# Kernel optimization log

Hardware: AMD Instinct MI355X
Metric: run time of the kernel (lower is better)

Reference implementation:

```python
import jax, jax.numpy as jnp
from jax import lax
import numpy as np

D_MODEL = 1024
BATCH = 2
SEQ = 8192
DEPTH = 1

M_HEADS = 4
M_HEAD_DIM = D_MODEL // M_HEADS
M_WIDTH = M_HEADS * M_HEAD_DIM
M_CONV = 4
M_CHUNK = 128
R_HEAD_DIM = 64
R_WIDTH = D_MODEL
R_HEADS = R_WIDTH // R_HEAD_DIM
R_DECAY_RANK = 64
R_AAA_RANK = 64
R_GATE_RANK = 128
R_GN_EPS = 64e-5
D_FF = 128 * ((8 * D_MODEL // 3 + 127) // 128)
LN_EPS = 1e-5
ALPHA = (2 * DEPTH) ** 0.25
BETA = (8 * DEPTH) ** -0.25
R_COLS = 3 * R_WIDTH + R_DECAY_RANK + R_AAA_RANK + R_GATE_RANK
W_IN_SPLITS = (M_WIDTH, M_WIDTH, M_WIDTH, M_WIDTH, M_HEADS, M_HEADS, R_COLS, D_MODEL, D_MODEL)
W_IN_COLS = 4 * M_WIDTH + 2 * M_HEADS + R_COLS + 2 * D_MODEL
R_SPLITS = (R_WIDTH, R_WIDTH, R_WIDTH, R_DECAY_RANK, R_AAA_RANK, R_GATE_RANK)


def _offsets(sizes):
    return [int(o) for o in np.cumsum(np.asarray(sizes))[:-1]]


def layer_norm(x, g, b, eps=LN_EPS):
    xf = x.astype(jnp.float32)
    mu = jnp.mean(xf, axis=-1, keepdims=True)
    var = jnp.mean(jnp.square(xf - mu), axis=-1, keepdims=True)
    return ((xf - mu) * lax.rsqrt(var + eps) * g + b).astype(x.dtype)


def swiglu(x, w_gate, w_up, w_down):
    return (jax.nn.silu(x @ w_gate) * (x @ w_up)) @ w_down


def causal_dwconv(x, w, b):
    k_w = w.shape[0]
    t = x.shape[1]
    xp = jnp.pad(x, ((0, 0), (k_w - 1, 0), (0, 0)))
    out = b
    for j in range(k_w):
        out = out + xp[:, j:j + t] * w[j]
    return out


def mlstm_chunkwise(q, k, v, i_pre, log_f):
    bsz, nh, t, dh = q.shape
    nc = t // M_CHUNK
    q = q.reshape(bsz, nh, nc, M_CHUNK, dh) * dh ** -0.5
    k = k.reshape(bsz, nh, nc, M_CHUNK, dh)
    v = v.reshape(bsz, nh, nc, M_CHUNK, dh)
    i_pre = i_pre.reshape(bsz, nh, nc, M_CHUNK)
    b = jnp.cumsum(log_f.reshape(bsz, nh, nc, M_CHUNK), axis=-1)
    g = b[..., -1]
    a = g[..., None] - b + i_pre
    m_loc = jnp.max(a, axis=-1)
    wa = jnp.exp(a - m_loc[..., None])
    c_loc = jnp.einsum('bhcs,bhcsk,bhcsv->bhckv', wa, k, v)
    n_loc = jnp.einsum('bhcs,bhcsk->bhck', wa, k)

    def step(carry, xs):
        c_st, n_st, m_st = carry
        g_c, m_c, cc, nn = xs
        m_new = jnp.maximum(g_c + m_st, m_c)
        s_old = jnp.exp(g_c + m_st - m_new)
        s_new = jnp.exp(m_c - m_new)
        c_next = s_old[..., None, None] * c_st + s_new[..., None, None] * cc
        n_next = s_old[..., None] * n_st + s_new[..., None] * nn
        return (c_next, n_next, m_new), (c_st, n_st, m_st)

    init = (jnp.zeros((bsz, nh, dh, dh), q.dtype), jnp.zeros((bsz, nh, dh), q.dtype),
            jnp.zeros((bsz, nh), q.dtype))
    xs = (jnp.moveaxis(g, 2, 0), jnp.moveaxis(m_loc, 2, 0), jnp.moveaxis(c_loc, 2, 0),
          jnp.moveaxis(n_loc, 2, 0))
    _, (c_prev, n_prev, m_prev) = lax.scan(step, init, xs)
    c_prev = jnp.moveaxis(c_prev, 0, 2)
    n_prev = jnp.moveaxis(n_prev, 0, 2)
    m_prev = jnp.moveaxis(m_prev, 0, 2)

    causal = jnp.tril(jnp.ones((M_CHUNK, M_CHUNK), dtype=bool))
    d_log = b[..., :, None] - b[..., None, :] + i_pre[..., None, :]
    d_log = jnp.where(causal, d_log, -jnp.inf)
    inter = b + m_prev[..., None]
    m_t = jnp.maximum(jnp.max(d_log, axis=-1), inter)
    s = jnp.einsum('bhctd,bhcsd->bhcts', q, k) * jnp.exp(d_log - m_t[..., None])
    s_inter = jnp.exp(inter - m_t)
    num = (jnp.einsum('bhcts,bhcsv->bhctv', s, v)
           + s_inter[..., None] * jnp.einsum('bhctk,bhckv->bhctv', q, c_prev))
    den = jnp.sum(s, axis=-1) + s_inter * jnp.einsum('bhctk,bhck->bhct', q, n_prev)
    h = num / jnp.maximum(jnp.abs(den), jnp.exp(-m_t))[..., None]
    return h.reshape(bsz, nh, t, dh)


def rwkv7_recurrence(r, w, k, v, a, b):
    bsz, _, nh, n = r.shape

    def step(st, xs):
        r_t, w_t, k_t, v_t, a_t, b_t = xs
        sa = jnp.einsum('bhvk,bhk->bhv', st, a_t)
        st = st * w_t[:, :, None, :] + sa[..., None] * b_t[:, :, None, :] + v_t[..., None] * k_t[:, :, None, :]
        return st, jnp.einsum('bhvk,bhk->bhv', st, r_t)

    xs = tuple(jnp.moveaxis(z, 1, 0) for z in (r, w, k, v, a, b))
    _, y = lax.scan(step, jnp.zeros((bsz, nh, n, n), r.dtype), xs)
    return jnp.moveaxis(y, 0, 1)


def token_mixer(h, w_in, m_conv_w, m_conv_b, m_i_bias, m_f_bias, m_norm_g, r_mu, r_w0, r_w2,
                r_a0, r_a2, r_g2, r_k_k, r_k_a, r_r_k, r_gn_g, r_gn_b, w_branch_a, w_branch_b, w_out):
    bsz, t, _ = h.shape
    f32 = jnp.float32
    p = h @ w_in
    mq, mk, mv, mo, mi, mf, rc, gate_a, gate_b = jnp.split(p, _offsets(W_IN_SPLITS), axis=-1)

    qk = jax.nn.silu(causal_dwconv(jnp.concatenate([mq, mk], axis=-1), m_conv_w, m_conv_b))
    mq, mk = jnp.split(qk, 2, axis=-1)

    def mheads(z):
        return z.reshape(bsz, t, M_HEADS, M_HEAD_DIM).transpose(0, 2, 1, 3).astype(f32)

    i_pre = (mi + m_i_bias).astype(f32).transpose(0, 2, 1)
    log_f = jax.nn.log_sigmoid((mf + m_f_bias).astype(f32)).transpose(0, 2, 1)
    hm = mlstm_chunkwise(mheads(mq), mheads(mk), mheads(mv), i_pre, log_f)
    mu = jnp.mean(hm, axis=-1, keepdims=True)
    var = jnp.mean(jnp.square(hm - mu), axis=-1, keepdims=True)
    hm = ((hm - mu) * lax.rsqrt(var + LN_EPS)).transpose(0, 2, 1, 3).reshape(bsz, t, M_WIDTH).astype(h.dtype)
    hm = hm * m_norm_g * jax.nn.sigmoid(mo)
    y_a = hm @ w_branch_a

    rc_prev = jnp.pad(rc, ((0, 0), (1, 0), (0, 0)))[:, :-1]
    rc = rc + (rc_prev - rc) * r_mu
    rr, rk, rv, wd, ad, gd = jnp.split(rc, _offsets(R_SPLITS), axis=-1)
    w_log = -jax.nn.softplus(-(r_w0 + jnp.tanh(wd) @ r_w2)) - 0.5
    decay = jnp.exp(-jnp.exp(w_log.astype(f32)))
    a = jax.nn.sigmoid(r_a0 + ad @ r_a2)
    g = jax.nn.sigmoid(gd) @ r_g2

    def rheads(z):
        return z.reshape(bsz, t, R_HEADS, R_HEAD_DIM).astype(f32)

    kk = rheads(rk * r_k_k)
    kk = kk / jnp.maximum(jnp.sqrt(jnp.sum(jnp.square(kk), axis=-1, keepdims=True)), 1e-12)
    rk = rk * (1 + (a - 1) * r_k_a)
    r_h, k_h, v_h, a_h = rheads(rr), rheads(rk), rheads(rv), rheads(a)
    yr = rwkv7_recurrence(r_h, rheads(decay), k_h, v_h, -kk, kk * a_h)
    mu = jnp.mean(yr, axis=-1, keepdims=True)
    var = jnp.mean(jnp.square(yr - mu), axis=-1, keepdims=True)
    yr = ((yr - mu) * lax.rsqrt(var + R_GN_EPS)).reshape(bsz, t, R_WIDTH) * r_gn_g + r_gn_b
    bonus = jnp.sum(r_h * k_h * r_r_k, axis=-1, keepdims=True) * v_h
    yr = (yr + bonus.reshape(bsz, t, R_WIDTH)).astype(h.dtype) * g
    y_b = yr @ w_branch_b

    merged = jax.nn.sigmoid(gate_a) * y_a + jax.nn.sigmoid(gate_b) * y_b
    return merged @ w_out


def setup_inputs(seed: int = 0) -> dict:
    key = jax.random.key(seed)
    ks = iter(jax.random.split(key, 48))
    d = D_MODEL

    def nrm(shape, std):
        return jax.random.normal(next(ks), (DEPTH,) + shape, jnp.float32) * std

    x = jax.random.normal(next(ks), (BATCH, SEQ, d), jnp.float32)
    ffn1_w_gate = nrm((d, D_FF), d ** -0.5)
    ffn1_w_up = nrm((d, D_FF), BETA * d ** -0.5)
    ffn1_w_down = nrm((D_FF, d), BETA * D_FF ** -0.5)
    ln1_g = 1.0 + nrm((d,), 0.02)
    ln1_b = nrm((d,), 0.02)
    col_scale = np.ones((W_IN_COLS,), np.float32)
    mv0 = 2 * M_WIDTH
    col_scale[mv0:mv0 + M_WIDTH] = BETA
    rv0 = 4 * M_WIDTH + 2 * M_HEADS + 2 * R_WIDTH
    col_scale[rv0:rv0 + R_WIDTH] = BETA
    w_in = nrm((d, W_IN_COLS), d ** -0.5) * jnp.asarray(col_scale)
    m_conv_w = nrm((M_CONV, 2 * M_WIDTH), M_CONV ** -0.5)
    m_conv_b = nrm((2 * M_WIDTH,), 0.02)
    m_i_bias = nrm((M_HEADS,), 0.1)
    m_f_bias = jnp.linspace(3.0, 6.0, M_HEADS, dtype=jnp.float32) + nrm((M_HEADS,), 0.1)
    m_norm_g = 1.0 + nrm((M_WIDTH,), 0.02)
    r_mu = jax.random.uniform(next(ks), (DEPTH, R_COLS), jnp.float32, 0.2, 0.8)
    ramp = jnp.arange(R_WIDTH, dtype=jnp.float32) / (R_WIDTH - 1)
    r_w0 = -6.0 + 5.0 * ramp ** 0.85 + nrm((R_WIDTH,), 0.1)
    r_w2 = nrm((R_DECAY_RANK, R_WIDTH), 0.1 * R_DECAY_RANK ** -0.5)
    r_a0 = nrm((R_WIDTH,), 0.1)
    r_a2 = nrm((R_AAA_RANK, R_WIDTH), 0.1 * R_AAA_RANK ** -0.5)
    r_g2 = nrm((R_GATE_RANK, R_WIDTH), R_GATE_RANK ** -0.5)
    r_k_k = 0.85 + nrm((R_WIDTH,), 0.02)
    r_k_a = 1.0 + nrm((R_WIDTH,), 0.02)
    r_r_k = nrm((R_HEADS, R_HEAD_DIM), 0.1)
    r_gn_g = 1.0 + nrm((R_WIDTH,), 0.02)
    r_gn_b = nrm((R_WIDTH,), 0.02)
    w_branch_a = nrm((M_WIDTH, d), BETA * M_WIDTH ** -0.5)
    w_branch_b = nrm((R_WIDTH, d), BETA * R_WIDTH ** -0.5)
    w_out = nrm((d, d), BETA * d ** -0.5)
    ln2_g = 1.0 + nrm((d,), 0.02)
    ln2_b = nrm((d,), 0.02)
    ffn2_w_gate = nrm((d, D_FF), d ** -0.5)
    ffn2_w_up = nrm((d, D_FF), BETA * d ** -0.5)
    ffn2_w_down = nrm((D_FF, d), BETA * D_FF ** -0.5)
    ln3_g = 1.0 + nrm((d,), 0.02)
    ln3_b = nrm((d,), 0.02)
    return {'x': x, 'ffn1_w_gate': ffn1_w_gate, 'ffn1_w_up': ffn1_w_up, 'ffn1_w_down': ffn1_w_down,
            'ln1_g': ln1_g, 'ln1_b': ln1_b, 'w_in': w_in, 'm_conv_w': m_conv_w, 'm_conv_b': m_conv_b,
            'm_i_bias': m_i_bias, 'm_f_bias': m_f_bias, 'm_norm_g': m_norm_g, 'r_mu': r_mu, 'r_w0': r_w0,
            'r_w2': r_w2, 'r_a0': r_a0, 'r_a2': r_a2, 'r_g2': r_g2, 'r_k_k': r_k_k, 'r_k_a': r_k_a,
            'r_r_k': r_r_k, 'r_gn_g': r_gn_g, 'r_gn_b': r_gn_b, 'w_branch_a': w_branch_a,
            'w_branch_b': w_branch_b, 'w_out': w_out, 'ln2_g': ln2_g, 'ln2_b': ln2_b,
            'ffn2_w_gate': ffn2_w_gate, 'ffn2_w_up': ffn2_w_up, 'ffn2_w_down': ffn2_w_down,
            'ln3_g': ln3_g, 'ln3_b': ln3_b}


def reference(x, ffn1_w_gate, ffn1_w_up, ffn1_w_down, ln1_g, ln1_b, w_in, m_conv_w, m_conv_b,
              m_i_bias, m_f_bias, m_norm_g, r_mu, r_w0, r_w2, r_a0, r_a2, r_g2, r_k_k, r_k_a, r_r_k,
              r_gn_g, r_gn_b, w_branch_a, w_branch_b, w_out, ln2_g, ln2_b, ffn2_w_gate, ffn2_w_up,
              ffn2_w_down, ln3_g, ln3_b):
    for l in range(DEPTH):
        x = layer_norm(ALPHA * x + 0.5 * swiglu(x, ffn1_w_gate[l], ffn1_w_up[l], ffn1_w_down[l]),
# ... rest of the reference not shown
```

## Files before the change

kernel.hip:

```cpp
#include <hip/hip_runtime.h>
#include <hip/hip_cooperative_groups.h>
#include <cstdio>
#include <cstdint>
namespace cg = cooperative_groups;
namespace pg8 {
#define PG8_LAS __attribute__((address_space(3)))
typedef unsigned short bf16_t;
typedef short bf16x8 __attribute__((ext_vector_type(8)));
typedef float f32x4 __attribute__((ext_vector_type(4)));
typedef unsigned u32x4 __attribute__((ext_vector_type(4)));
constexpr int BM = 256, BK = 64, HALF = 128, HTB = HALF * BK * 2  , STAGE_BYTES = 8 * HTB, NXCD = 8, WGM = 8;

__host__ __device__ __forceinline__ int lds_byte(int r, int c) { const int st = (r >> 4) * 2 + (c >> 5), rr = r & 15, cc = c & 31, ob = rr * 64 + cc * 2; return st * 1024 + (ob ^ (((ob >> 9) & 1) << 5)); }
__host__ __device__ __forceinline__ void stage_rc(int b, int& R, int& C) { const int st = b / 1024, sb = b % 1024, swz = sb ^ (((sb >> 9) & 1) << 5); R = (st >> 1) * 16 + swz / 64; C = (st & 1) * 32 + (swz % 64) / 2; }
__host__ __device__ __forceinline__ int perm32(int rho) { const int n = rho >> 4, i = rho & 15; return 8 * (i >> 2) + 4 * n + (i & 3); }

struct Unit { int pm, pn; };
struct Gemm { const bf16_t* A; const bf16_t* Bt; int M, N, K; };

struct StaticOrder {
    int nM, nN, nwg, G, c;
    __host__ __device__ void init(int M, int N, int G_, int c_) { nM = M / BM; nN = N / BM; nwg = nM * nN; G = G_; c = c_; }
    __host__ __device__ bool next(int i, Unit& u) const {
        const long L = (long)i * G + c; if (L >= nwg) return false;
// ... 387 lines not shown
    for (int hf = 0; hf < 2; ++hf) {
        f32x16 acc[4];
#pragma unroll
        for (int i = 0; i < 4; ++i)
#pragma unroll
            for (int j = 0; j < 16; ++j) acc[i][j] = 0.f;
#pragma unroll 2
        for (int ks = 0; ks < 8; ++ks) {
            const bf16x8 a = *(const LAS bf16x8*)(VT + (wave * 32 + lr_) * 136 + ks * 16 + 8 * lh);
#pragma unroll
            for (int nt = 0; nt < 4; ++nt) { const bf16x8 bb = *(const LAS bf16x8*)(KT + ((hf * 4 + nt) * 32 + lr_) * 136 + ks * 16 + 8 * lh); acc[nt] = MFMA32(a, bb, acc[nt]); }
        }
        bf16* cb0 = CB + (wave * 32 + 4 * lh) * 256 + hf * 128 + lr_;
#pragma unroll
        for (int nt = 0; nt < 4; ++nt)
#pragma unroll
            for (int r = 0; r < 16; ++r) cb0[((r & 3) + 8 * (r >> 2)) * 256 + nt * 32] = (bf16)f2bf(acc[nt][r]);
    }
    __syncthreads();
}
__device__ __forceinline__ void mlstm_passB(const Ptrs& P, int gtid, int gthreads) {
    bf16* CB = (bf16*)(P.ws + WS_E); float* NL = (float*)(P.ws + WS_NLOC); const float* GC = (const float*)(P.ws + WS_GC);
    for (int i = gtid; i < 8 * 16384; i += gthreads) {
        const int bh = i >> 14, e4 = i & 16383; float st[4] = {0.f, 0.f, 0.f, 0.f};
#pragma unroll 4
        for (int c = 0; c < 64; ++c) { unsigned long long* p = (unsigned long long*)(CB + ((size_t)(bh * 64 + c) * 65536 + e4 * 4)); const unsigned long long w = *p;
            const float dec = __expf(GC[bh * 64 + c]); const unsigned lo = (unsigned)w, hi = (unsigned)(w >> 32);
            *p = (unsigned long long)pk2(st[0], st[1]) | ((unsigned long long)pk2(st[2], st[3]) << 32);
            st[0] = st[0] * dec + bfl(lo); st[1] = st[1] * dec + bfh(lo); st[2] = st[2] * dec + bfl(hi); st[3] = st[3] * dec + bfh(hi); }
    }
    for (int i = gtid; i < 8 * 256; i += gthreads) { const int bh = i >> 8, d = i & 255; float st = 0.f;
        for (int c = 0; c < 64; ++c) { float* p = NL + (bh * 64 + c) * 256 + d; const float v = *p; *p = st; st = st * __expf(GC[bh * 64 + c]) + v; } }
}
__device__ __forceinline__ void mlstm_passC(const Ptrs& P, LAS unsigned char* lds, int unit, int tid, int wave, int lane) {
    asm volatile("" : "+v"(tid), "+v"(lane));
    const bf16* MQ = (const bf16*)(P.ws + WS_B); const bf16* MK = (const bf16*)(P.ws + WS_C); bf16* MV = (bf16*)(P.ws + WS_D); const float* gates = (const float*)(P.ws + WS_GATES);
    const bf16* CT = (const bf16*)(P.ws + WS_E) + (size_t)unit * 65536; const float* NP = (const float*)(P.ws + WS_NLOC) + unit * 256;
    const int c = unit & 63, h = (unit >> 6) & 3, b = unit >> 8, row0 = b * T + c * 128;
    LAS bf16* Q = (LAS bf16*)lds; LAS bf16* K = (LAS bf16*)(lds + 67584); LAS bf16* SS = K; LAS bf16* VT = (LAS bf16*)(lds + 67584 + 34816);
    LAS float* fbv = (LAS float*)(lds + 137216); LAS float* es = fbv + 128; LAS float* tmp = es + 128; LAS float* iv = tmp + 128; LAS float* npv = iv + 128; LAS float* den = npv + 256;
    LAS float* Hs = (LAS float*)lds;
    chunk_gates(gates, row0, h, tmp, fbv, iv, tid);
    if (tid < 128) es[tid] = __expf(iv[tid] - fbv[tid]);
    if (tid < 256) npv[tid] = NP[tid];
    { const int s = tid & 127, g = tid >> 7; const int row = row0 + s, t = c * 128 + s;
#pragma unroll 2
      for (int i = 0; i < 8; ++i) { const int d0 = g * 64 + i * 8; float qv[8], kv[8];
          conv8(MQ, row, t, h * 256 + d0, P.cw, P.cb, h * 256 + d0, 0.0625f, qv); conv8(MK, row, t, h * 256 + d0, P.cw, P.cb, 1024 + h * 256 + d0, 1.0f, kv);
          v4u wq, wk; wq.x = pk2(qv[0], qv[1]); wq.y = pk2(qv[2], qv[3]); wq.z = pk2(qv[4], qv[5]); wq.w = pk2(qv[6], qv[7]);
          wk.x = pk2(kv[0], kv[1]); wk.y = pk2(kv[2], kv[3]); wk.z = pk2(kv[4], kv[5]); wk.w = pk2(kv[6], kv[7]);
          *(LAS v4u*)(Q + s * 264 + d0) = wq; *(LAS v4u*)(K + s * 264 + d0) = wk; } }
    __syncthreads();
    const int lr_ = lane & 31, lh = lane >> 5, rt = wave >> 1, wp = wave & 1;
    {
        f32x16 sacc[2];
#pragma unroll
        for (int i = 0; i < 2; ++i)
#pragma unroll
            for (int j = 0; j < 16; ++j) sacc[i][j] = 0.f;
#pragma unroll 4
        for (int ks = 0; ks < 16; ++ks) {
            const bf16x8 a = *(const LAS bf16x8*)(Q + (rt * 32 + lr_) * 264 + ks * 16 + 8 * lh);
#pragma unroll
            for (int j = 0; j < 2; ++j) { const bf16x8 bb = *(const LAS bf16x8*)(K + ((wp * 2 + j) * 32 + lr_) * 264 + ks * 16 + 8 * lh); sacc[j] = MFMA32(a, bb, sacc[j]); }
        }
        __syncthreads();
#pragma unroll
        for (int j = 0; j < 2; ++j) { const int s = (wp * 2 + j) * 32 + lr_; const float e = es[s];
#pragma unroll
            for (int r = 0; r < 16; ++r) { const int t = rt * 32 + (r & 3) + 8 * (r >> 2) + 4 * lh; SS[t * 136 + s] = (bf16)f2bf(s <= t ? sacc[j][r] * e : 0.f); } }
    }
    f32x16 acc[2][2];
#pragma unroll
    for (int i = 0; i < 2; ++i)
#pragma unroll
        for (int j = 0; j < 2; ++j)
#pragma unroll
            for (int r = 0; r < 16; ++r) acc[i][j][r] = 0.f;
#pragma unroll 2
    for (int ks = 0; ks < 16; ++ks) {
        const bf16x8 a = *(const LAS bf16x8*)(Q + (rt * 32 + lr_) * 264 + ks * 16 + 8 * lh);
#pragma unroll
        for (int hv = 0; hv < 2; ++hv)
#pragma unroll
            for (int j = 0; j < 2; ++j) { const int v = hv * 128 + (wp * 2 + j) * 32 + lr_; const bf16x8 bb = *(const bf16x8*)(CT + (size_t)v * 256 + ks * 16 + 8 * lh); acc[hv][j] = MFMA32(a, bb, acc[hv][j]); }
    }
    for (int hv = 0; hv < 2; ++hv) {
        { const int s = tid & 127, g = tid >> 7; const int row = row0 + s;
#pragma unroll
          for (int i = 0; i < 4; ++i) { const int d0 = g * 32 + i * 8; float xv[8]; unpack8(*(const v4u*)(MV + (size_t)row * 1024 + h * 256 + hv * 128 + d0), xv);
#pragma unroll
              for (int j = 0; j < 8; ++j) VT[(d0 + j) * 136 + s] = (bf16)f2bf(xv[j]); } }
        __syncthreads();
        if (hv == 0 && tid < 128) { float s1 = 0.f; for (int j = 0; j < 128; ++j) s1 += bf1(SS[tid * 136 + j]); float s2 = 0.f; for (int j = 0; j < 256; ++j) s2 += bf1(Q[tid * 264 + j]) * npv[j]; den[tid] = s1 + s2; }
#pragma unroll 2
        for (int ks = 0; ks < 8; ++ks) {
            const bf16x8 a = *(const LAS bf16x8*)(SS + (rt * 32 + lr_) * 136 + ks * 16 + 8 * lh);
#pragma unroll
            for (int j = 0; j < 2; ++j) { const bf16x8 bb = *(const LAS bf16x8*)(VT + ((wp * 2 + j) * 32 + lr_) * 136 + ks * 16 + 8 * lh);
                if (hv == 0) acc[0][j] = MFMA32(a, bb, acc[0][j]); else acc[1][j] = MFMA32(a, bb, acc[1][j]); }
        }
        __syncthreads();
    }
    { LAS float* hs0 = Hs + (rt * 32 + 4 * lh) * 260 + wp * 64 + lr_;
#pragma unroll
      for (int r = 0; r < 16; ++r) { const int t = rt * 32 + (r & 3) + 8 * (r >> 2) + 4 * lh; const float eb = __expf(fbv[t]); const float sc = eb / fmaxf(fabsf(eb * den[t]), 1.0f);
#pragma unroll
          for (int hv = 0; hv < 2; ++hv)
#pragma unroll
              for (int j = 0; j < 2; ++j) hs0[((r & 3) + 8 * (r >> 2)) * 260 + hv * 128 + j * 32] = acc[hv][j][r] * sc; } }
    __syncthreads();
    for (int i = 0; i < 16; ++i) { const int t = wave * 16 + i; float x[4]; float s = 0.f;
#pragma unroll
        for (int j = 0; j < 4; ++j) { x[j] = Hs[t * 260 + lane + 64 * j]; s += x[j]; }
        const float mean = wave_sum(s) * (1.f / 256.f); float s2 = 0.f;
#pragma unroll
        for (int j = 0; j < 4; ++j) { x[j] -= mean; s2 += x[j] * x[j]; }
        const float rstd = 1.f / sqrtf(wave_sum(s2) * (1.f / 256.f) + 1e-5f);
#pragma unroll
        for (int j = 0; j < 4; ++j) { const int v = lane + 64 * j; MV[(size_t)(row0 + t) * 1024 + h * 256 + v] = (bf16)f2bf(x[j] * rstd * P.mng[h * 256 + v]); } }
    __syncthreads();
}

__device__ __forceinline__ float dpp_xor1(float x) { return __builtin_bit_cast(float, __builtin_amdgcn_update_dpp(0, __builtin_bit_cast(int, x), 0xB1, 0xF, 0xF, true)); }
__device__ __forceinline__ float dpp_xor2(float x) { return __builtin_bit_cast(float, __builtin_amdgcn_update_dpp(0, __builtin_bit_cast(int, x), 0x4E, 0xF, 0xF, true)); }
__device__ __forceinline__ float dpp_hmir(float x) { return __builtin_bit_cast(float, __builtin_amdgcn_update_dpp(0, __builtin_bit_cast(int, x), 0x141, 0xF, 0xF, true)); }
__device__ __forceinline__ float red8(float x) { x += dpp_xor1(x); x += dpp_xor2(x); x += dpp_hmir(x); return x; }
__device__ __forceinline__ void shift8(const bf16* X, int ld, int row, int t, int col0, const float* mu, float (&o)[8]) {
    float xc[8]; unpack8(*(const v4u*)(X + (size_t)row * ld + col0), xc);
    float xp[8];
    if (t > 0) unpack8(*(const v4u*)(X + (size_t)(row - 1) * ld + col0), xp); else {
#pragma unroll
        for (int j = 0; j < 8; ++j) xp[j] = 0.f; }
#pragma unroll
    for (int j = 0; j < 8; ++j) o[j] = xc[j] + (xp[j] - xc[j]) * mu[j];
}
__device__ __forceinline__ float dpp_rmir(float x) { return __builtin_bit_cast(float, __builtin_amdgcn_update_dpp(0, __builtin_bit_cast(int, x), 0x140, 0xF, 0xF, true)); }
__device__ __forceinline__ float red16(float x) { x += dpp_xor1(x); x += dpp_xor2(x); x += dpp_hmir(x); x += dpp_rmir(x); return x; }
struct RawRows { v4u rc, rp, kc, kp, wc, wp, ac, ap, vc, vp; };
__device__ __forceinline__ void rw_load(RawRows& R, const bf16* RR, const bf16* RK, const bf16* RV, const bf16* LR, int row, int t, int hc, int c0, int vcol, bool dov) {
    const v4u z = {0u, 0u, 0u, 0u};
    R.rc = *(const v4u*)(RR + (size_t)row * 1024 + hc); R.kc = *(const v4u*)(RK + (size_t)row * 1024 + hc);
    R.wc = *(const v4u*)(LR + (size_t)row * 256 + c0); R.ac = *(const v4u*)(LR + (size_t)row * 256 + 64 + c0);
    if (t > 0) { R.rp = *(const v4u*)(RR + (size_t)(row - 1) * 1024 + hc); R.kp = *(const v4u*)(RK + (size_t)(row - 1) * 1024 + hc);
        R.wp = *(const v4u*)(LR + (size_t)(row - 1) * 256 + c0); R.ap = *(const v4u*)(LR + (size_t)(row - 1) * 256 + 64 + c0); }
    else { R.rp = z; R.kp = z; R.wp = z; R.ap = z; }
    if (dov) { R.vc = *(const v4u*)(RV + (size_t)row * 1024 + vcol); R.vp = t > 0 ? *(const v4u*)(RV + (size_t)(row - 1) * 1024 + vcol) : z; } else { R.vc = z; R.vp = z; }
}
__device__ __forceinline__ void lerp8(const v4u c, const v4u p, const float (&mu)[8], float (&o)[8]) {
    float xc[8], xp[8]; unpack8(c, xc); unpack8(p, xp);
#pragma unroll
    for (int j = 0; j < 8; ++j) o[j] = xc[j] + (xp[j] - xc[j]) * mu[j];
}
__device__ __forceinline__ void rwkv_unit(const Ptrs& P, LAS unsigned char* lds, int unit, int tid, int wave, int lane) {
    const bf16* RR = (const bf16*)(P.ws + WS_B); const bf16* RK = (const bf16*)(P.ws + WS_C); const bf16* RV = (const bf16*)(P.ws + WS_RV); const bf16* LR = (const bf16*)(P.ws + WS_LR);
    bf16* YR = (bf16*)(P.ws + WS_YR); float* CTB = (float*)(P.ws + WS_CT);
    const bf16* W2T = (const bf16*)(P.ws + WS_W2T); const bf16* A2T = (const bf16*)(P.ws + WS_A2T);
    const int rg = unit & 7, h = (unit >> 3) & 15, b = unit >> 7;
    LAS float* Wd = (LAS float*)lds;
    LAS float* Aa = Wd + 4096;
    LAS float* Bb = Aa + 4096;
    LAS float* Kp = Bb + 4096;
    LAS float* RW = Kp + 4096;
    LAS float* AL = RW + 4096;
    LAS bf16* TW = (LAS bf16*)(AL + 4096);
    LAS bf16* TA = TW + 64 * 72;
    LAS float* Vv = (LAS float*)(TA + 64 * 72);
    LAS float* SC = Vv + 512;
    LAS float* YB = SC + 128;
    const int tok = tid >> 3, part = tid & 7, c0 = part * 8, hc = h * 64 + c0, vcol = h * 64 + rg * 8;
    float kkc[8], kac[8], rrk[8], mur[8], muk[8], muw[8], mua[8], muv[8];
#pragma unroll
    for (int j = 0; j < 8; ++j) { kkc[j] = P.rkk[hc + j]; kac[j] = P.rka[hc + j]; rrk[j] = P.rrk[hc + j]; mur[j] = P.rmu[hc + j]; muk[j] = P.rmu[1024 + hc + j]; muw[j] = P.rmu[3072 + c0 + j]; mua[j] = P.rmu[3136 + c0 + j]; muv[j] = P.rmu[2048 + vcol + j]; }
    const int lr_ = lane & 31, lh = lane >> 5;
    const int mat = wave >> 2, mrt = (wave >> 1) & 1, mct = wave & 1, mcc = mct * 32 + lr_;
    bf16x8 bfr[4];
    { const bf16* Bg = (mat ? A2T : W2T) + (size_t)(h * 64 + mcc) * 64;
#pragma unroll
      for (int ks = 0; ks < 4; ++ks) bfr[ks] = *(const bf16x8*)(Bg + ks * 16 + 8 * lh); }
    const float mbias = mat ? P.ra0[h * 64 + mcc] : P.rw0[h * 64 + mcc];
    const int rl = lane >> 4, q4 = (lane & 15) * 4, ro = (wave & 1) * 4 + rl;
    f32x4 S = {0.f, 0.f, 0.f, 0.f};
    RawRows R; rw_load(R, RR, RK, RV, LR, b * T + tok, tok, hc, c0, vcol, part == 0);
    for (int ch = 0; ch < T / 64; ++ch) {
        const int t = ch * 64 + tok, row = b * T + t;
        float r8[8], k8[8];
        lerp8(R.rc, R.rp, mur, r8); lerp8(R.kc, R.kp, muk, k8);
        { float w8[8], a8[8]; lerp8(R.wc, R.wp, muw, w8); lerp8(R.ac, R.ap, mua, a8);
#pragma unroll
          for (int j = 0; j < 8; ++j) { const float e2 = __expf(2.f * w8[j]); w8[j] = 1.f - 2.f / (e2 + 1.f); }
          v4u pw, pa; pw.x = pk2(w8[0], w8[1]); pw.y = pk2(w8[2], w8[3]); pw.z = pk2(w8[4], w8[5]); pw.w = pk2(w8[6], w8[7]);
          pa.x = pk2(a8[0], a8[1]); pa.y = pk2(a8[2], a8[3]); pa.z = pk2(a8[4], a8[5]); pa.w = pk2(a8[6], a8[7]);
          *(LAS v4u*)(TW + tok * 72 + c0) = pw; *(LAS v4u*)(TA + tok * 72 + c0) = pa; }
        if (part == 0) { float v8[8]; lerp8(R.vc, R.vp, muv, v8);
#pragma unroll
            for (int j = 0; j < 8; ++j) Vv[tok * 8 + j] = v8[j]; }
        if (ch + 1 < T / 64) rw_load(R, RR, RK, RV, LR, row + 64, t + 64, hc, c0, vcol, part == 0);
        __syncthreads();
        {
            const LAS bf16* As = mat ? TA : TW;
            f32x16 acc;
#pragma unroll
            for (int j = 0; j < 16; ++j) acc[j] = 0.f;
#pragma unroll
            for (int ks = 0; ks < 4; ++ks) { const bf16x8 a = *(const LAS bf16x8*)(As + (mrt * 32 + lr_) * 72 + ks * 16 + 8 * lh); acc = MFMA32(a, bfr[ks], acc); }
#pragma unroll
            for (int r = 0; r < 16; ++r) { const int tk = mrt * 32 + (r & 3) + 8 * (r >> 2) + 4 * lh; const float z = mbias + acc[r];
                if (mat) AL[tk * 64 + mcc] = sigm(z);
                else { const float sp = fmaxf(-z, 0.f) + __logf(1.f + __expf(-fabsf(z))); Wd[tk * 64 + mcc] = __expf(-__expf(-sp - 0.5f)); } }
        }
        __syncthreads();
        {
            float ss = 0.f, kkv[8];
#pragma unroll
            for (int j = 0; j < 8; ++j) { kkv[j] = k8[j] * kkc[j]; ss += kkv[j] * kkv[j]; }
            ss = red8(ss);
            const float inv = 1.0f / fmaxf(sqrtf(ss), 1e-12f);
            float br = 0.f, kr = 0.f, cs = 0.f;
            const f32x4 al0 = *(const LAS f32x4*)(AL + tok * 64 + c0), al1 = *(const LAS f32x4*)(AL + tok * 64 + c0 + 4), wd0 = *(const LAS f32x4*)(Wd + tok * 64 + c0), wd1 = *(const LAS f32x4*)(Wd + tok * 64 + c0 + 4);
            f32x4 oa[2], ob[2], ok[2], orw[2];
#pragma unroll
            for (int j = 0; j < 8; ++j) { const float al = j < 4 ? al0[j & 3] : al1[j & 3], w = j < 4 ? wd0[j & 3] : wd1[j & 3], kk = kkv[j] * inv, kp = k8[j] * (1.f + (al - 1.f) * kac[j]), bb = kk * al;
                oa[j >> 2][j & 3] = -kk; ob[j >> 2][j & 3] = bb; ok[j >> 2][j & 3] = kp; orw[j >> 2][j & 3] = r8[j] * w;
                br += bb * r8[j]; kr += kp * r8[j]; cs += r8[j] * kp * rrk[j]; }
#pragma unroll
            for (int i = 0; i < 2; ++i) { *(LAS f32x4*)(Aa + tok * 64 + c0 + 4 * i) = oa[i]; *(LAS f32x4*)(Bb + tok * 64 + c0 + 4 * i) = ob[i]; *(LAS f32x4*)(Kp + tok * 64 + c0 + 4 * i) = ok[i]; *(LAS f32x4*)(RW + tok * 64 + c0 + 4 * i) = orw[i]; }
            br = red8(br); kr = red8(kr); cs = red8(cs);
            if (part == 0) { SC[tok * 2] = br; SC[tok * 2 + 1] = kr; if (rg == 0) CTB[(size_t)row * 16 + h] = cs; }
        }
        __syncthreads();
        if (wave < 2) {
            f32x4 a = *(const LAS f32x4*)(Aa + q4), y = *(const LAS f32x4*)(RW + q4), w = *(const LAS f32x4*)(Wd + q4), bb = *(const LAS f32x4*)(Bb + q4), k = *(const LAS f32x4*)(Kp + q4);
            float vv = Vv[ro], brr = SC[0], krr = SC[1];
#pragma unroll 2
            for (int tk = 0; tk < 64; ++tk) {
                const int tn = tk < 63 ? tk + 1 : 63;
                const f32x4 an = *(const LAS f32x4*)(Aa + tn * 64 + q4), yn = *(const LAS f32x4*)(RW + tn * 64 + q4), wn = *(const LAS f32x4*)(Wd + tn * 64 + q4), bn = *(const LAS f32x4*)(Bb + tn * 64 + q4), kn = *(const LAS f32x4*)(Kp + tn * 64 + q4);
                const float vn = Vv[tn * 8 + ro], brn = SC[tn * 2], krn = SC[tn * 2 + 1];
                float psa = (S[0] * a[0] + S[1] * a[1]) + (S[2] * a[2] + S[3] * a[3]);
                float py = (S[0] * y[0] + S[1] * y[1]) + (S[2] * y[2] + S[3] * y[3]);
                const f32x4 u = k * vv, sw = S * w;
                psa = red16(psa); py = red16(py);
                S = sw + (bb * psa + u);
                if (q4 == 0) YB[tk * 8 + ro] = py + psa * brr + vv * krr;
                a = an; y = yn; w = wn; bb = bn; k = kn; vv = vn; brr = brn; krr = krn;
            }
        }
        __syncthreads();
        if (tid < 64) { v4u o; o.x = pk2(YB[tid * 8 + 0], YB[tid * 8 + 1]); o.y = pk2(YB[tid * 8 + 2], YB[tid * 8 + 3]); o.z = pk2(YB[tid * 8 + 4], YB[tid * 8 + 5]); o.w = pk2(YB[tid * 8 + 6], YB[tid * 8 + 7]);
            *(v4u*)(YR + (size_t)(b * T + ch * 64 + tid) * 1024 + vcol) = o; }
    }
}
__device__ __forceinline__ void rwkv_post(const Ptrs& P, LAS unsigned char* lds, int tile, int tid, int wave, int lane) {
    const bf16* RV = (const bf16*)(P.ws + WS_RV); const bf16* LR = (const bf16*)(P.ws + WS_LR); bf16* YR = (bf16*)(P.ws + WS_YR); const float* CTB = (const float*)(P.ws + WS_CT);
    const bf16* G2T = (const bf16*)(P.ws + WS_G2T);
    LAS bf16* SG = (LAS bf16*)lds;
    LAS float* ST = (LAS float*)(lds + 64 * 136 * 2);
    const int tok = tid >> 3, part = tid & 7, row = tile * 64 + tok, t = row & (T - 1);
#pragma unroll
    for (int i = 0; i < 2; ++i) { const int c0 = part * 16 + i * 8; float mu[8], g8[8];
#pragma unroll
        for (int j = 0; j < 8; ++j) mu[j] = P.rmu[3200 + c0 + j];
        shift8(LR, 256, row, t, 128 + c0, mu, g8);
        v4u pg; pg.x = pk2(sigm(g8[0]), sigm(g8[1])); pg.y = pk2(sigm(g8[2]), sigm(g8[3])); pg.z = pk2(sigm(g8[4]), sigm(g8[5])); pg.w = pk2(sigm(g8[6]), sigm(g8[7]));
        *(LAS v4u*)(SG + tok * 136 + c0) = pg; }
#pragma unroll
    for (int i = 0; i < 2; ++i) { const int hd = part * 2 + i; float s = 0.f, s2 = 0.f;
#pragma unroll
        for (int k = 0; k < 8; ++k) { float x8[8]; unpack8(*(const v4u*)(YR + (size_t)row * 1024 + hd * 64 + k * 8), x8);
#pragma unroll
            for (int j = 0; j < 8; ++j) { s += x8[j]; s2 += x8[j] * x8[j]; } }
        const float mean = s * (1.f / 64.f); const float var = fmaxf(s2 * (1.f / 64.f) - mean * mean, 0.f);
        ST[(tok * 16 + hd) * 2] = mean; ST[(tok * 16 + hd) * 2 + 1] = 1.f / sqrtf(var + 64e-5f); }
    __syncthreads();
    const int lr_ = lane & 31, lh = lane >> 5;
    for (int hf = 0; hf < 2; ++hf) {
        f32x16 acc[2][2];
#pragma unroll
        for (int i = 0; i < 2; ++i)
#pragma unroll
            for (int j = 0; j < 2; ++j)
#pragma unroll
                for (int r = 0; r < 16; ++r) acc[i][j][r] = 0.f;
        const int cbase = wave * 128 + hf * 64;
#pragma unroll 2
        for (int ks = 0; ks < 8; ++ks) {
            bf16x8 a[2];
#pragma unroll
            for (int i = 0; i < 2; ++i) a[i] = *(const LAS bf16x8*)(SG + (i * 32 + lr_) * 136 + ks * 16 + 8 * lh);
#pragma unroll
            for (int j = 0; j < 2; ++j) { const bf16x8 bb = *(const bf16x8*)(G2T + (size_t)(cbase + j * 32 + lr_) * 128 + ks * 16 + 8 * lh);
#pragma unroll
                for (int i = 0; i < 2; ++i) acc[i][j] = MFMA32(a[i], bb, acc[i][j]); }
        }
        LAS bf16* GL = (LAS bf16*)(lds + 32768) + wave * (64 * 72);
#pragma unroll
        for (int j = 0; j < 2; ++j)
#pragma unroll
            for (int i = 0; i < 2; ++i)
#pragma unroll
                for (int r = 0; r < 16; ++r) GL[(i * 32 + (r & 3) + 8 * (r >> 2) + 4 * lh) * 72 + j * 32 + lr_] = (bf16)f2bf(acc[i][j][r]);
        asm volatile("s_waitcnt lgkmcnt(0)" ::: "memory");
        const int c8 = (lane & 7) * 8, chn0 = cbase + c8, hd = chn0 >> 6;
        float gg[8], gb[8], muv[8];
#pragma unroll
        for (int j = 0; j < 8; ++j) { gg[j] = P.gng[chn0 + j]; gb[j] = P.gnb[chn0 + j]; muv[j] = P.rmu[2048 + chn0 + j]; }
#pragma unroll 1
        for (int p = 0; p < 8; ++p) { const int tk = p * 8 + (lane >> 3), rw_ = tile * 64 + tk, tt = rw_ & (T - 1);
            float y8[8], v8[8], g8[8]; unpack8(*(const v4u*)(YR + (size_t)rw_ * 1024 + chn0), y8); shift8(RV, 1024, rw_, tt, chn0, muv, v8); unpack8(*(const LAS v4u*)(GL + tk * 72 + c8), g8);
            const float mean = ST[(tk * 16 + hd) * 2], rstd = ST[(tk * 16 + hd) * 2 + 1], ctv = CTB[(size_t)rw_ * 16 + hd];
            float o[8];
#pragma unroll
            for (int j = 0; j < 8; ++j) o[j] = (((y8[j] - mean) * rstd * gg[j] + gb[j]) + ctv * v8[j]) * g8[j];
            v4u w; w.x = pk2(o[0], o[1]); w.y = pk2(o[2], o[3]); w.z = pk2(o[4], o[5]); w.w = pk2(o[6], o[7]);
            *(v4u*)(YR + (size_t)rw_ * 1024 + chn0) = w; }
        asm volatile("s_waitcnt lgkmcnt(0)" ::: "memory");
    }
    __syncthreads();
}

struct Args { Ptrs p; int ph_lo, ph_hi, coop, pad; };
constexpr int N_PHASES = 18;
__global__ void __launch_bounds__(NTHR, 2) mk_fwd(Args args) {
    extern __shared__ __attribute__((aligned(16))) unsigned char lds_raw[];
    LAS unsigned char* lds = (LAS unsigned char*)lds_raw;
    const Ptrs& P = args.p;
    const int tid = threadIdx.x, lane = tid & 63, wave = __builtin_amdgcn_readfirstlane(tid >> 6);
    const int G = gridDim.x, bx = blockIdx.x, gw = bx * NWAVES + wave, NGW = G * NWAVES;
    unsigned char* ws = P.ws;
    bf16* XB = (bf16*)(ws + WS_XB); bf16* HB = (bf16*)(ws + WS_H);
    bf16* BB = (bf16*)(ws + WS_B); bf16* CBf = (bf16*)(ws + WS_C); bf16* DB = (bf16*)(ws + WS_D);
    const int lo = args.ph_lo, hi = args.ph_hi;
#ifndef PH_MASK
#define PH_MASK 0x3FFFF
#endif
#define IN(k) ((((PH_MASK) >> (k)) & 1) && lo <= (k) && (k) < hi)
#ifndef REP_MASK
#define REP_MASK 0
#endif
#define REP(k) for (int rep_ = 0; rep_ < ((((REP_MASK) >> (k)) & 1) + 1); ++rep_)
#define SEAM(k) do { if (IN(k) && IN((k) + 1)) { cg::this_grid().sync(); } } while (0)
    LAS float* scr = (LAS float*)(lds + wave * 16384);

    if (IN(0)) REP(0) {
        conv_mat<1>(P.f1g, P.f1u, FF, D, (bf16*)(ws + WS_WF), 5632, scr, gw, NGW, lane);
        conv_mat<0>(P.f1d, nullptr, D, FF, (bf16*)(ws + WS_WFD), 1024, scr, gw, NGW, lane);
        conv_mat<2>(P.win, nullptr, WIN_LD, D, (bf16*)(ws + WS_WIN1), 3328, scr, gw, NGW, lane);
        conv_mat<3>(P.win, nullptr, WIN_LD, D, (bf16*)(ws + WS_WIN2), 3328, scr, gw, NGW, lane);
        conv_mat<4>(P.win, nullptr, WIN_LD, D, (bf16*)(ws + WS_WIN3), 3072, scr, gw, NGW, lane);
        conv_mat<0>(P.wa, nullptr, D, D, (bf16*)(ws + WS_WA), 1024, scr, gw, NGW, lane);
        conv_mat<0>(P.wb, nullptr, D, D, (bf16*)(ws + WS_WB), 1024, scr, gw, NGW, lane);
        conv_mat<0>(P.wo, nullptr, D, D, (bf16*)(ws + WS_WO), 1024, scr, gw, NGW, lane);
        conv_mat<0>(P.rw2, nullptr, D, 64, (bf16*)(ws + WS_W2T), 1024, scr, gw, NGW, lane);
        conv_mat<0>(P.ra2, nullptr, D, 64, (bf16*)(ws + WS_A2T), 1024, scr, gw, NGW, lane);
        conv_mat<0>(P.rg2, nullptr, D, 128, (bf16*)(ws + WS_G2T), 1024, scr, gw, NGW, lane);
        cvt_rows_bf16(P.x, XB, gw, NGW, lane);
    }
    SEAM(0);
    if (IN(1)) REP(1) { pg8::Gemm g{XB, (const bf16*)(ws + WS_WF), M, 5632, D}; pg8::StaticOrder S; S.init(M, 5632, G, bx); pg8::EpiSwiGLU E{HB, FF};
        pg8::gemm_phase<pg8::EpiSwiGLU, pg8::StaticOrder, true, true>(lds, g, S, E); }
    SEAM(1);
    if (IN(2)) { pg8::Gemm g{HB, (const bf16*)(ws + WS_WFD), M, D, FF}; pg8::StaticOrder S; S.init(M, D, G, bx); pg8::EpiResid E{P.x, P.out, D, ALPHA, 0.5f};
        pg8::gemm_phase<pg8::EpiResid, pg8::StaticOrder, true, true>(lds, g, S, E); }
    SEAM(2);
    if (IN(3)) {
        ln_rows(P.out, P.ln1g, P.ln1b, P.out, XB, gw, NGW, lane);
        conv_mat<1>(P.f2g, P.f2u, FF, D, (bf16*)(ws + WS_WF), 5632, scr, gw, NGW, lane);
        conv_mat<0>(P.f2d, nullptr, D, FF, (bf16*)(ws + WS_WFD), 1024, scr, gw, NGW, lane);
    }
    SEAM(3);
    if (IN(4)) REP(4) { pg8::Gemm g{XB, (const bf16*)(ws + WS_WIN1), M, 3328, D}; pg8::StaticOrder S; S.init(M, 3328, G, bx);
        typedef pg8::EpiSplit<0, (long)(WS_C - WS_B) / 2, (long)(WS_D - WS_B) / 2> EP; EP E{BB, nullptr, (float*)(ws + WS_GATES), P.ib, P.fb};
        pg8::gemm_phase<EP, pg8::StaticOrder, true, true>(lds, g, S, E); }
    SEAM(4);
    if (IN(5)) REP(5) { for (int u = bx; u < 512; u += G) mlstm_passA(P, lds, u, tid, wave, lane); }
    SEAM(5);
    if (IN(6)) { mlstm_passB(P, bx * NTHR + tid, G * NTHR); }
    SEAM(6);
    if (IN(7)) { for (int u = bx; u < 512; u += G) mlstm_passC(P, lds, u, tid, wave, lane); }
    SEAM(7);
    if (IN(8)) REP(8) { pg8::Gemm g{XB, (const bf16*)(ws + WS_WIN2), M, 3328, D}; pg8::StaticOrder S; S.init(M, 3328, G, bx);
        typedef pg8::EpiSplit<1, (long)(WS_C - WS_B) / 2, (long)(WS_RV - WS_B) / 2> EP; EP E{BB, (bf16*)(ws + WS_LR), nullptr, nullptr, nullptr};
        pg8::gemm_phase<EP, pg8::StaticOrder, true, true>(lds, g, S, E); }
    SEAM(8);
    if (IN(9)) REP(9) { for (int u = bx; u < 256; u += G) rwkv_unit(P, lds, u, tid, wave, lane); }
    SEAM(9);
    if (IN(10)) { for (int u = bx; u < M / 64; u += G) rwkv_post(P, lds, u, tid, wave, lane); }
    SEAM(10);
    if (IN(11)) { pg8::Gemm g{XB, (const bf16*)(ws + WS_WIN3), M, 3072, D}; pg8::StaticOrder S; S.init(M, 3072, G, bx);
        typedef pg8::EpiSplit<2, -(long)(WS_D - WS_C) / 2, -(long)(WS_D - WS_B) / 2> EP; EP E{DB, nullptr, nullptr, nullptr, nullptr};
        pg8::gemm_phase<EP, pg8::StaticOrder, true, true>(lds, g, S, E); }
    SEAM(11);
    if (IN(12)) {
        { pg8::Gemm g{DB, (const bf16*)(ws + WS_WA), M, D, D}; pg8::StaticOrder S; S.init(M, D, G, bx); pg8::EpiBranch<false> E{CBf, nullptr};
          pg8::gemm_phase<pg8::EpiBranch<false>, pg8::StaticOrder, true, true>(lds, g, S, E); }
        __syncthreads();
        { pg8::Gemm g{(const bf16*)(ws + WS_YR), (const bf16*)(ws + WS_WB), M, D, D}; pg8::StaticOrder S; S.init(M, D, G, bx); pg8::EpiBranch<true> E{BB, CBf};
          pg8::gemm_phase<pg8::EpiBranch<true>, pg8::StaticOrder, true, true>(lds, g, S, E); }
    }
    SEAM(12);
    if (IN(13)) { pg8::Gemm g{BB, (const bf16*)(ws + WS_WO), M, D, D}; pg8::StaticOrder S; S.init(M, D, G, bx); pg8::EpiResid E{P.out, P.out, D, ALPHA, 1.0f};
        pg8::gemm_phase<pg8::EpiResid, pg8::StaticOrder, true, true>(lds, g, S, E); }
    SEAM(13);
    if (IN(14)) { ln_rows(P.out, P.ln2g, P.ln2b, P.out, XB, gw, NGW, lane); }
// ... 41 lines not shown
```

Measured before the change: 3.549 ms.

## Warp-specialize RWKV scan: overlap recurrence with next-chunk prep via double-buffered LDS

The RWKV-7 recurrence unit is restructured so that two waves run the serial state recurrence while four other waves prepare the next 32-token chunk (lerps, MFMA decay/aaa projections, normalisation) into a second LDS buffer, and another wave flushes outputs. The chunk size drops from 64 to 32 tokens, and the recurrence is split into three segments interleaved with the prep phases. Recurrence waves get raised scheduling priority. This aims to hide the prep and barrier cost behind the latency-bound serial scan, at the cost of more barriers per token and a larger LDS footprint.

After: 3.117 ms. 12.2% less time.

```diff
diff --git a/kernel.hip b/kernel.hip
--- a/kernel.hip
+++ b/kernel.hip
@@ -563,28 +563,25 @@
 #pragma unroll
     for (int j = 0; j < 8; ++j) o[j] = xc[j] + (xp[j] - xc[j]) * mu[j];
 }
+constexpr int RCH = 32, NRCH = T / RCH;
+struct RwBuf { LAS float *Wd, *Aa, *Bb, *Kp, *RW, *Vv, *SC, *YB; };
+__device__ __forceinline__ RwBuf rw_buf(LAS unsigned char* lds, int i) { LAS float* b = (LAS float*)(lds + i * 45056); RwBuf r; r.Wd = b; r.Aa = b + 2048; r.Bb = b + 4096; r.Kp = b + 6144; r.RW = b + 8192; r.Vv = b + 10240; r.SC = b + 10496; r.YB = b + 10560; return r; }
 __device__ __forceinline__ void rwkv_unit(const Ptrs& P, LAS unsigned char* lds, int unit, int tid, int wave, int lane) {
     const bf16* RR = (const bf16*)(P.ws + WS_B); const bf16* RK = (const bf16*)(P.ws + WS_C); const bf16* RV = (const bf16*)(P.ws + WS_RV); const bf16* LR = (const bf16*)(P.ws + WS_LR);
     bf16* YR = (bf16*)(P.ws + WS_YR); float* CTB = (float*)(P.ws + WS_CT);
     const bf16* W2T = (const bf16*)(P.ws + WS_W2T); const bf16* A2T = (const bf16*)(P.ws + WS_A2T);
     const int rg = unit & 7, h = (unit >> 3) & 15, b = unit >> 7;
-    LAS float* Wd = (LAS float*)lds;
-    LAS float* Aa = Wd + 4096;
-    LAS float* Bb = Aa + 4096;
-    LAS float* Kp = Bb + 4096;
-    LAS float* RW = Kp + 4096;
-    LAS float* AL = RW + 4096;
-    LAS bf16* TW = (LAS bf16*)(AL + 4096);
-    LAS bf16* TA = TW + 64 * 72;
-    LAS float* Vv = (LAS float*)(TA + 64 * 72);
-    LAS float* SC = Vv + 512;
-    LAS float* YB = SC + 128;
-    const int tok = tid >> 3, part = tid & 7, c0 = part * 8, hc = h * 64 + c0, vcol = h * 64 + rg * 8;
+    LAS float* AL = (LAS float*)(lds + 2 * 45056);
+    LAS bf16* TW = (LAS bf16*)(AL + 2048);
+    LAS bf16* TA = TW + 32 * 72;
+    const bool is_rec = wave < 2, is_prep = (wave & 2) != 0, is_flush = wave == 4;
+    const int pw = ((wave >> 2) << 1) | (wave & 1);
+    const int pt = pw * 64 + lane, tok = pt >> 3, part = pt & 7, c0 = part * 8, hc = h * 64 + c0, vcol = h * 64 + rg * 8;
     float kkc[8], kac[8], rrk[8], mur[8], muk[8], muw[8], mua[8], muv[8];
 #pragma unroll
     for (int j = 0; j < 8; ++j) { kkc[j] = P.rkk[hc + j]; kac[j] = P.rka[hc + j]; rrk[j] = P.rrk[hc + j]; mur[j] = P.rmu[hc + j]; muk[j] = P.rmu[1024 + hc + j]; muw[j] = P.rmu[3072 + c0 + j]; mua[j] = P.rmu[3136 + c0 + j]; muv[j] = P.rmu[2048 + vcol + j]; }
     const int lr_ = lane & 31, lh = lane >> 5;
-    const int mat = wave >> 2, mrt = (wave >> 1) & 1, mct = wave & 1, mcc = mct * 32 + lr_;
+    const int mat = (pw >> 1) & 1, mct = pw & 1, mcc = mct * 32 + lr_;
     bf16x8 bfr[4];
     { const bf16* Bg = (mat ? A2T : W2T) + (size_t)(h * 64 + mcc) * 64;
 #pragma unroll
@@ -592,75 +589,73 @@
     const float mbias = mat ? P.ra0[h * 64 + mcc] : P.rw0[h * 64 + mcc];
     const int rl = lane >> 4, q4 = (lane & 15) * 4, ro = (wave & 1) * 4 + rl;
     f32x4 S = {0.f, 0.f, 0.f, 0.f};
-    RawRows R; rw_load(R, RR, RK, RV, LR, b * T + tok, tok, hc, c0, vcol, part == 0);
-    for (int ch = 0; ch < T / 64; ++ch) {
-        const int t = ch * 64 + tok, row = b * T + t;
-        float r8[8], k8[8];
-        lerp8(R.rc, R.rp, mur, r8); lerp8(R.kc, R.kp, muk, k8);
-        { float w8[8], a8[8]; lerp8(R.wc, R.wp, muw, w8); lerp8(R.ac, R.ap, mua, a8);
-#pragma unroll
-          for (int j = 0; j < 8; ++j) { const float e2 = __expf(2.f * w8[j]); w8[j] = 1.f - 2.f / (e2 + 1.f); }
-          v4u pw, pa; pw.x = pk2(w8[0], w8[1]); pw.y = pk2(w8[2], w8[3]); pw.z = pk2(w8[4], w8[5]); pw.w = pk2(w8[6], w8[7]);
-          pa.x = pk2(a8[0], a8[1]); pa.y = pk2(a8[2], a8[3]); pa.z = pk2(a8[4], a8[5]); pa.w = pk2(a8[6], a8[7]);
-          *(LAS v4u*)(TW + tok * 72 + c0) = pw; *(LAS v4u*)(TA + tok * 72 + c0) = pa; }
-        if (part == 0) { float v8[8]; lerp8(R.vc, R.vp, muv, v8);
-#pragma unroll
-            for (int j = 0; j < 8; ++j) Vv[tok * 8 + j] = v8[j]; }
-        if (ch + 1 < T / 64) rw_load(R, RR, RK, RV, LR, row + 64, t + 64, hc, c0, vcol, part == 0);
+    RawRows R; float r8[8], k8[8];
+    if (is_prep) rw_load(R, RR, RK, RV, LR, b * T + tok, tok, hc, c0, vcol, part == 0);
+#define PREP1(cc) do { const RwBuf B_ = rw_buf(lds, (cc) & 1); const int t_ = (cc) * RCH + tok, row_ = b * T + t_; \
+        lerp8(R.rc, R.rp, mur, r8); lerp8(R.kc, R.kp, muk, k8); \
+        { float w8[8], a8[8]; lerp8(R.wc, R.wp, muw, w8); lerp8(R.ac, R.ap, mua, a8); \
+          _Pragma("unroll") for (int j = 0; j < 8; ++j) { const float e2 = __expf(2.f * w8[j]); w8[j] = 1.f - 2.f / (e2 + 1.f); } \
+          v4u pw, pa; pw.x = pk2(w8[0], w8[1]); pw.y = pk2(w8[2], w8[3]); pw.z = pk2(w8[4], w8[5]); pw.w = pk2(w8[6], w8[7]); \
+          pa.x = pk2(a8[0], a8[1]); pa.y = pk2(a8[2], a8[3]); pa.z = pk2(a8[4], a8[5]); pa.w = pk2(a8[6], a8[7]); \
+          *(LAS v4u*)(TW + tok * 72 + c0) = pw; *(LAS v4u*)(TA + tok * 72 + c0) = pa; } \
+        if (part == 0) { float v8[8]; lerp8(R.vc, R.vp, muv, v8); _Pragma("unroll") for (int j = 0; j < 8; ++j) B_.Vv[tok * 8 + j] = v8[j]; } \
+        if ((cc) + 1 < NRCH) rw_load(R, RR, RK, RV, LR, row_ + RCH, t_ + RCH, hc, c0, vcol, part == 0); } while (0)
+#define PREP2(cc) do { const RwBuf B_ = rw_buf(lds, (cc) & 1); const LAS bf16* As = mat ? TA : TW; f32x16 acc; \
+        _Pragma("unroll") for (int j = 0; j < 16; ++j) acc[j] = 0.f; \
+        _Pragma("unroll") for (int ks = 0; ks < 4; ++ks) { const bf16x8 a = *(const LAS bf16x8*)(As + lr_ * 72 + ks * 16 + 8 * lh); acc = MFMA32(a, bfr[ks], acc); } \
+        _Pragma("unroll") for (int r = 0; r < 16; ++r) { const int tk = (r & 3) + 8 * (r >> 2) + 4 * lh; const float z = mbias + acc[r]; \
+            if (mat) AL[tk * 64 + mcc] = sigm(z); \
+            else { const float sp = fmaxf(-z, 0.f) + __logf(1.f + __expf(-fabsf(z))); B_.Wd[tk * 64 + mcc] = __expf(-__expf(-sp - 0.5f)); } } } while (0)
+#define PREP3(cc) do { const RwBuf B_ = rw_buf(lds, (cc) & 1); const int row_ = b * T + (cc) * RCH + tok; float ss = 0.f, kkv[8]; \
+        _Pragma("unroll") for (int j = 0; j < 8; ++j) { kkv[j] = k8[j] * kkc[j]; ss += kkv[j] * kkv[j]; } \
+        ss = red8(ss); const float inv = 1.0f / fmaxf(sqrtf(ss), 1e-12f); float br = 0.f, kr = 0.f, cs = 0.f; \
+        const f32x4 al0 = *(const LAS f32x4*)(AL + tok * 64 + c0), al1 = *(const LAS f32x4*)(AL + tok * 64 + c0 + 4), wd0 = *(const LAS f32x4*)(B_.Wd + tok * 64 + c0), wd1 = *(const LAS f32x4*)(B_.Wd + tok * 64 + c0 + 4); \
+        f32x4 oa[2], ob[2], ok[2], orw[2]; \
+        _Pragma("unroll") for (int j = 0; j < 8; ++j) { const float al = j < 4 ? al0[j & 3] : al1[j & 3], w = j < 4 ? wd0[j & 3] : wd1[j & 3], kk = kkv[j] * inv, kp = k8[j] * (1.f + (al - 1.f) * kac[j]), bb = kk * al; \
+            oa[j >> 2][j & 3] = -kk; ob[j >> 2][j & 3] = bb; ok[j >> 2][j & 3] = kp; orw[j >> 2][j & 3] = r8[j] * w; br += bb * r8[j]; kr += kp * r8[j]; cs += r8[j] * kp * rrk[j]; } \
+        _Pragma("unroll") for (int i = 0; i < 2; ++i) { *(LAS f32x4*)(B_.Aa + tok * 64 + c0 + 4 * i) = oa[i]; *(LAS f32x4*)(B_.Bb + tok * 64 + c0 + 4 * i) = ob[i]; *(LAS f32x4*)(B_.Kp + tok * 64 + c0 + 4 * i) = ok[i]; *(LAS f32x4*)(B_.RW + tok * 64 + c0 + 4 * i) = orw[i]; } \
+        br = red8(br); kr = red8(kr); cs = red8(cs); \
+        if (part == 0) { B_.SC[tok * 2] = br; B_.SC[tok * 2 + 1] = kr; if (rg == 0) CTB[(size_t)row_ * 16 + h] = cs; } } while (0)
+#define RECSEG(cc, lo, hi) do { const RwBuf B_ = rw_buf(lds, (cc) & 1); \
+        f32x4 a = *(const LAS f32x4*)(B_.Aa + (lo) * 64 + q4), y = *(const LAS f32x4*)(B_.RW + (lo) * 64 + q4), w = *(const LAS f32x4*)(B_.Wd + (lo) * 64 + q4), bb = *(const LAS f32x4*)(B_.Bb + (lo) * 64 + q4), k = *(const LAS f32x4*)(B_.Kp + (lo) * 64 + q4); \
+        float vv = B_.Vv[(lo) * 8 + ro], brr = B_.SC[(lo) * 2], krr = B_.SC[(lo) * 2 + 1]; \
+        _Pragma("unroll 2") for (int tk = (lo); tk < (hi); ++tk) { const int tn = tk + 1 < (hi) ? tk + 1 : tk; \
+            const f32x4 an = *(const LAS f32x4*)(B_.Aa + tn * 64 + q4), yn = *(const LAS f32x4*)(B_.RW + tn * 64 + q4), wn = *(const LAS f32x4*)(B_.Wd + tn * 64 + q4), bn = *(const LAS f32x4*)(B_.Bb + tn * 64 + q4), kn = *(const LAS f32x4*)(B_.Kp + tn * 64 + q4); \
+            const float vn = B_.Vv[tn * 8 + ro], brn = B_.SC[tn * 2], krn = B_.SC[tn * 2 + 1]; \
+            float psa = (S[0] * a[0] + S[1] * a[1]) + (S[2] * a[2] + S[3] * a[3]); float py = (S[0] * y[0] + S[1] * y[1]) + (S[2] * y[2] + S[3] * y[3]); \
+            const f32x4 u = k * vv, sw = S * w; psa = red16(psa); py = red16(py); S = sw + (bb * psa + u); \
+            B_.YB[tk * 8 + ro] = py + psa * brr + vv * krr; \
+            a = an; y = yn; w = wn; bb = bn; k = kn; vv = vn; brr = brn; krr = krn; } } while (0)
+    if (is_prep) PREP1(0);
+    __syncthreads();
+    if (is_prep) PREP2(0);
+    __syncthreads();
+    if (is_prep) PREP3(0);
+    __syncthreads();
+    if (is_rec) __builtin_amdgcn_s_setprio(3);
+    for (int ch = 0; ch < NRCH; ++ch) {
+        if (is_rec) RECSEG(ch, 0, 10);
+        if (is_prep && ch + 1 < NRCH) PREP1(ch + 1);
+        if (is_flush && ch > 0 && lane < 32) { const RwBuf B_ = rw_buf(lds, (ch - 1) & 1); const LAS float* yb = B_.YB + lane * 8;
+            v4u o; o.x = pk2(yb[0], yb[1]); o.y = pk2(yb[2], yb[3]); o.z = pk2(yb[4], yb[5]); o.w = pk2(yb[6], yb[7]);
+            *(v4u*)(YR + (size_t)(b * T + (ch - 1) * RCH + lane) * 1024 + vcol) = o; }
         __syncthreads();
-        {
-            const LAS bf16* As = mat ? TA : TW;
-            f32x16 acc;
-#pragma unroll
-            for (int j = 0; j < 16; ++j) acc[j] = 0.f;
-#pragma unroll
-            for (int ks = 0; ks < 4; ++ks) { const bf16x8 a = *(const LAS bf16x8*)(As + (mrt * 32 + lr_) * 72 + ks * 16 + 8 * lh); acc = MFMA32(a, bfr[ks], acc); }
-#pragma unroll
-            for (int r = 0; r < 16; ++r) { const int tk = mrt * 32 + (r & 3) + 8 * (r >> 2) + 4 * lh; const float z = mbias + acc[r];
-                if (mat) AL[tk * 64 + mcc] = sigm(z);
-                else { const float sp = fmaxf(-z, 0.f) + __logf(1.f + __expf(-fabsf(z))); Wd[tk * 64 + mcc] = __expf(-__expf(-sp - 0.5f)); } }
-        }
+        if (is_rec) RECSEG(ch, 10, 22);
+        if (is_prep && ch + 1 < NRCH) PREP2(ch + 1);
         __syncthreads();
-        {
-            float ss = 0.f, kkv[8];
-#pragma unroll
-            for (int j = 0; j < 8; ++j) { kkv[j] = k8[j] * kkc[j]; ss += kkv[j] * kkv[j]; }
-            ss = red8(ss);
-            const float inv = 1.0f / fmaxf(sqrtf(ss), 1e-12f);
-            float br = 0.f, kr = 0.f, cs = 0.f;
-            const f32x4 al0 = *(const LAS f32x4*)(AL + tok * 64 + c0), al1 = *(const LAS f32x4*)(AL + tok * 64 + c0 + 4), wd0 = *(const LAS f32x4*)(Wd + tok * 64 + c0), wd1 = *(const LAS f32x4*)(Wd + tok * 64 + c0 + 4);
-            f32x4 oa[2], ob[2], ok[2], orw[2];
-#pragma unroll
-            for (int j = 0; j < 8; ++j) { const float al = j < 4 ? al0[j & 3] : al1[j & 3], w = j < 4 ? wd0[j & 3] : wd1[j & 3], kk = kkv[j] * inv, kp = k8[j] * (1.f + (al - 1.f) * kac[j]), bb = kk * al;
-                oa[j >> 2][j & 3] = -kk; ob[j >> 2][j & 3] = bb; ok[j >> 2][j & 3] = kp; orw[j >> 2][j & 3] = r8[j] * w;
-                br += bb * r8[j]; kr += kp * r8[j]; cs += r8[j] * kp * rrk[j]; }
-#pragma unroll
-            for (int i = 0; i < 2; ++i) { *(LAS f32x4*)(Aa + tok * 64 + c0 + 4 * i) = oa[i]; *(LAS f32x4*)(Bb + tok * 64 + c0 + 4 * i) = ob[i]; *(LAS f32x4*)(Kp + tok * 64 + c0 + 4 * i) = ok[i]; *(LAS f32x4*)(RW + tok * 64 + c0 + 4 * i) = orw[i]; }
-            br = red8(br); kr = red8(kr); cs = red8(cs);
-            if (part == 0) { SC[tok * 2] = br; SC[tok * 2 + 1] = kr; if (rg == 0) CTB[(size_t)row * 16 + h] = cs; }
-        }
+        if (is_rec) RECSEG(ch, 22, 32);
+        if (is_prep && ch + 1 < NRCH) PREP3(ch + 1);
         __syncthreads();
-        if (wave < 2) {
-            f32x4 a = *(const LAS f32x4*)(Aa + q4), y = *(const LAS f32x4*)(RW + q4), w = *(const LAS f32x4*)(Wd + q4), bb = *(const LAS f32x4*)(Bb + q4), k = *(const LAS f32x4*)(Kp + q4);
-            float vv = Vv[ro], brr = SC[0], krr = SC[1];
-#pragma unroll 2
-            for (int tk = 0; tk < 64; ++tk) {
-                const int tn = tk < 63 ? tk + 1 : 63;
-                const f32x4 an = *(const LAS f32x4*)(Aa + tn * 64 + q4), yn = *(const LAS f32x4*)(RW + tn * 64 + q4), wn = *(const LAS f32x4*)(Wd + tn * 64 + q4), bn = *(const LAS f32x4*)(Bb + tn * 64 + q4), kn = *(const LAS f32x4*)(Kp + tn * 64 + q4);
-                const float vn = Vv[tn * 8 + ro], brn = SC[tn * 2], krn = SC[tn * 2 + 1];
-                float psa = (S[0] * a[0] + S[1] * a[1]) + (S[2] * a[2] + S[3] * a[3]);
-                float py = (S[0] * y[0] + S[1] * y[1]) + (S[2] * y[2] + S[3] * y[3]);
-                const f32x4 u = k * vv, sw = S * w;
-                psa = red16(psa); py = red16(py);
-                S = sw + (bb * psa + u);
-                if (q4 == 0) YB[tk * 8 + ro] = py + psa * brr + vv * krr;
-                a = an; y = yn; w = wn; bb = bn; k = kn; vv = vn; brr = brn; krr = krn;
-            }
-        }
-        __syncthreads();
-        if (tid < 64) { v4u o; o.x = pk2(YB[tid * 8 + 0], YB[tid * 8 + 1]); o.y = pk2(YB[tid * 8 + 2], YB[tid * 8 + 3]); o.z = pk2(YB[tid * 8 + 4], YB[tid * 8 + 5]); o.w = pk2(YB[tid * 8 + 6], YB[tid * 8 + 7]);
-            *(v4u*)(YR + (size_t)(b * T + ch * 64 + tid) * 1024 + vcol) = o; }
-    }
+    }
+    if (is_flush && lane < 32) { const RwBuf B_ = rw_buf(lds, (NRCH - 1) & 1); const LAS float* yb = B_.YB + lane * 8;
+        v4u o; o.x = pk2(yb[0], yb[1]); o.y = pk2(yb[2], yb[3]); o.z = pk2(yb[4], yb[5]); o.w = pk2(yb[6], yb[7]);
+        *(v4u*)(YR + (size_t)(b * T + (NRCH - 1) * RCH + lane) * 1024 + vcol) = o; }
+    __builtin_amdgcn_s_setprio(0);
+    __syncthreads();
+#undef PREP1
+#undef PREP2
+#undef PREP3
+#undef RECSEG
 }
 __device__ __forceinline__ void rwkv_post(const Ptrs& P, LAS unsigned char* lds, int tile, int tid, int wave, int lane) {
     const bf16* RV = (const bf16*)(P.ws + WS_RV); const bf16* LR = (const bf16*)(P.ws + WS_LR); bf16* YR = (bf16*)(P.ws + WS_YR); const float* CTB = (const float*)(P.ws + WS_CT);
```
